# Performance work log

Hardware: AMD Instinct MI355X
Metric: run time of the kernel (lower is better)

The kernel has to match this reference:

```python
import jax, jax.numpy as jnp
from jax import lax

D_MODEL = 1024
BATCH = 2
SEQ = 16384
DEPTH = 2
DEC_BATCH = 32
DEC_SEQ = 2048

HEAD_DIM = 64
A_HEADS = 8
A_WIDTH = A_HEADS * HEAD_DIM
A_PATTERNS = ((128, 1), (512, 4), (2048, 16))
ROPE_THETA = 500000.0
ROPE_DIM = HEAD_DIM // 4
B_HEADS = 4
B_KDIM = 32
B_VDIM = 64
B_QK = B_HEADS * B_KDIM
B_WIDTH = B_HEADS * B_VDIM
B_GATE_RANK = 16
B_GATE_TAU = 16.0
B_CHUNK = 64
C_HEADS = 4
C_DIM = 64
C_WIDTH = C_HEADS * C_DIM
C_CHUNK = 128
RET_THETA = 10000.0
IN_SPLITS = (A_WIDTH, A_WIDTH, A_WIDTH,
             B_QK, B_QK, B_WIDTH, B_WIDTH, 2 * B_GATE_RANK,
             C_WIDTH, C_WIDTH, C_WIDTH, C_WIDTH)
N_IN = 3 * A_WIDTH + 2 * B_QK + 2 * B_WIDTH + 2 * B_GATE_RANK + 4 * C_WIDTH
MIX_WIDTH = A_WIDTH + B_WIDTH + C_WIDTH
D_FF = 4 * D_MODEL
PLE_DIM = 256
EPS = 1e-6
NEG = -1e30


def rmsnorm(x, g):
    xf = x.astype(jnp.float32)
    y = xf * lax.rsqrt(jnp.mean(xf * xf, axis=-1, keepdims=True) + EPS)
    return (y * g.astype(jnp.float32)).astype(x.dtype)


def head_rmsnorm(x, g):
    b, s, h, d = x.shape
    return rmsnorm(x, g.reshape(h, d)).reshape(b, s, h * d)


def rotary(x, pos, rot_dim, theta):
    half = rot_dim // 2
    inv_freq = 1.0 / (theta ** (jnp.arange(half, dtype=jnp.float32) * (2.0 / rot_dim)))
    ang = pos[:, None] * inv_freq[None, :]
    cos = jnp.cos(ang)[None, :, None, :]
    sin = jnp.sin(ang)[None, :, None, :]
    x1 = x[..., :half]
    x2 = x[..., half:rot_dim]
    return jnp.concatenate([x1 * cos - x2 * sin, x2 * cos + x1 * sin, x[..., rot_dim:]], axis=-1)


def banded_attention(q, k, v, radius):
    n, L, h, d = q.shape
    w = radius
    nb = -(-L // w)
    lp = nb * w
    qb = jnp.pad(q, ((0, 0), (0, lp - L), (0, 0), (0, 0))).reshape(n, nb, w, h, d)

    def windows(t):
        tb = jnp.pad(t, ((0, 0), (w, lp - L + w), (0, 0), (0, 0))).reshape(n, nb + 2, w, h, d)
        return jnp.concatenate([tb[:, :-2], tb[:, 1:-1], tb[:, 2:]], axis=2)

    kw = windows(k)
    vw = windows(v)
    qpos = jnp.arange(nb)[:, None] * w + jnp.arange(w)[None, :]
    kpos = jnp.arange(nb)[:, None] * w - w + jnp.arange(3 * w)[None, :]
    rel = qpos[:, :, None] - kpos[:, None, :]
    mask = (jnp.abs(rel) <= radius) & (kpos[:, None, :] >= 0) & (kpos[:, None, :] < L)
    s = jnp.einsum('nbqhd,nbkhd->nbhqk', qb, kw)
    s = jnp.where(mask[None, :, None], s, NEG)
    m = jnp.max(s, axis=-1, keepdims=True)
    p = jnp.exp(s - m)
    den = jnp.sum(p, axis=-1, keepdims=True)
    o = jnp.einsum('nbhqk,nbkhd->nbqhd', p, vw) / jnp.swapaxes(den, 2, 3)
    lse = jnp.swapaxes((m + jnp.log(den))[..., 0], 2, 3)
    return o.reshape(n, lp, h, d)[:, :L], lse.reshape(n, lp, h)[:, :L]


def dilated_attention(q, k, v):
    b, s, h, d = q.shape
    outs = []
    lses = []
    for window, dil in A_PATTERNS:
        radius = window // (2 * dil)
        n_sub = s // dil

        def to_res(t):
            return t.reshape(b, n_sub, dil, h, d).transpose(0, 2, 1, 3, 4).reshape(b * dil, n_sub, h, d)

        o, lse = banded_attention(to_res(q), to_res(k), to_res(v), radius)
        outs.append(o.reshape(b, dil, n_sub, h, d).transpose(0, 2, 1, 3, 4).reshape(b, s, h, d))
        lses.append(lse.reshape(b, dil, n_sub, h).transpose(0, 2, 1, 3).reshape(b, s, h))
    wts = jax.nn.softmax(jnp.stack(lses), axis=0)
    return jnp.einsum('gbsh,gbshd->bshd', wts, jnp.stack(outs))


def gla_chunked(q, k, v, log_a, strict):
    bn, s, h, kd = q.shape
    vd = v.shape[-1]
    c = B_CHUNK
    nc = s // c

    def chunks(t):
        return t.reshape(bn, nc, c, h, t.shape[-1]).transpose(1, 0, 3, 2, 4)

    qc, kc, vc = chunks(q), chunks(k), chunks(v)
    bc = jnp.cumsum(chunks(log_a), axis=3)
    idx = jnp.arange(c)
    mask = (idx[None, :] < idx[:, None]) if strict else (idx[None, :] <= idx[:, None])

    def step(state, inp):
        qt, kt, vt, bt = inp
        inter = jnp.einsum('bhtk,bhkv->bhtv', qt * jnp.exp(bt), state)
        diff = bt[:, :, :, None, :] - bt[:, :, None, :, :]
        decay = jnp.exp(jnp.where(mask[:, :, None], diff, NEG))
        att = jnp.einsum('bhtk,bhsk,bhtsk->bhts', qt, kt, decay)
        intra = jnp.einsum('bhts,bhsv->bhtv', att, vt)
        blast = bt[:, :, -1:, :]
        new_state = jnp.exp(blast[:, :, 0, :])[..., None] * state + jnp.einsum(
            'bhsk,bhsv->bhkv', kt * jnp.exp(blast - bt), vt)
        return new_state, inter + intra

    _, o = lax.scan(step, jnp.zeros((bn, h, kd, vd), jnp.float32), (qc, kc, vc, bc))
    return o.transpose(1, 0, 3, 2, 4).reshape(bn, s, h, vd)


def retention_chunked(q, k, v, log_gamma, strict):
    bn, s, h, d = q.shape
    c = C_CHUNK
    nc = s // c
    qc = q.reshape(bn, nc, c, h, d)
    kc = k.reshape(bn, nc, c, h, d)
    vc = v.reshape(bn, nc, c, h, d)
    idx = jnp.arange(c, dtype=jnp.float32)
    rel = idx[:, None] - idx[None, :]
    mask = (rel > 0) if strict else (rel >= 0)
    dmat = jnp.where(mask[None], jnp.exp(jnp.where(mask, rel, 0.0)[None] * log_gamma[:, None, None]), 0.0)
    scores = jnp.einsum('bnthd,bnshd->bnhts', qc, kc) * dmat[None, None]
    intra = jnp.einsum('bnhts,bnshe->bnthe', scores, vc)
    kdec = jnp.exp((c - 1.0 - idx)[None, :] * log_gamma[:, None])
    chunk_kv = jnp.einsum('bnshd,bnshe,hs->nbhde', kc, vc, kdec)
    chunk_decay = jnp.exp(c * log_gamma)[None, :, None, None]

    def step(r, kv):
        return chunk_decay * r + kv, r

    _, r_prev = lax.scan(step, jnp.zeros((bn, h, d, d), jnp.float32), chunk_kv)
    qdec = jnp.exp((idx + 1.0)[None, :] * log_gamma[:, None])
    inter = jnp.einsum('bnthd,nbhde,ht->bnthe', qc, r_prev, qdec)
    return (intra + inter).reshape(bn, s, h, d)


def rev(t):
    return t[:, ::-1]


def trunk_layer(h, ple, ln_mix, w_in, attn_q_norm, attn_k_norm, gla_gate_up, gla_gate_bias,
                gla_out_norm, ret_decay_raw, ret_out_norm, w_out, ln_mlp, w_mlp_in, w_mlp_out,
                ln_pe, w_pe_gate, w_pe_proj):
    bn, s, _ = h.shape
    dt = h.dtype
    f32 = jnp.float32
    u = rmsnorm(h, ln_mix)
    z = (u @ w_in).astype(f32)
    points = []
    acc = 0
    for width in IN_SPLITS[:-1]:
        acc += width
        points.append(acc)
    aq, ak, av, bq, bk, bv, br, bg, cq, ck, cv, cg = jnp.split(z, points, axis=-1)
    pos = jnp.arange(s, dtype=f32)

    aq = rotary(rmsnorm(aq.reshape(bn, s, A_HEADS, HEAD_DIM), attn_q_norm), pos, ROPE_DIM, ROPE_THETA) * (HEAD_DIM ** -0.5)
    ak = rotary(rmsnorm(ak.reshape(bn, s, A_HEADS, HEAD_DIM), attn_k_norm), pos, ROPE_DIM, ROPE_THETA)
    av = av.reshape(bn, s, A_HEADS, HEAD_DIM)
    o_a = dilated_attention(aq, ak, av).reshape(bn, s, A_WIDTH)

    bq = bq.reshape(bn, s, B_HEADS, B_KDIM) * (B_KDIM ** -0.5)
    bk = bk.reshape(bn, s, B_HEADS, B_KDIM)
    bv = bv.reshape(bn, s, B_HEADS, B_VDIM)
    glr = bg.reshape(bn, s, 2, B_GATE_RANK)
    gate_logits = jnp.einsum('bsjr,jrk->jbsk', glr, gla_gate_up.astype(f32)) + gla_gate_bias.astype(f32)[:, None, None, :]
    log_a = (jax.nn.log_sigmoid(gate_logits) / B_GATE_TAU).reshape(2, bn, s, B_HEADS, B_KDIM)
    o_bf = gla_chunked(bq, bk, bv, log_a[0], False)
    o_bb = rev(gla_chunked(rev(bq), rev(bk), rev(bv), rev(log_a[1]), True))
    o_b = head_rmsnorm(o_bf + o_bb, gla_out_norm) * jax.nn.silu(br)

    cq = rotary(cq.reshape(bn, s, C_HEADS, C_DIM), pos, C_DIM, RET_THETA)
    ck = rotary(ck.reshape(bn, s, C_HEADS, C_DIM), pos, C_DIM, RET_THETA) * (C_DIM ** -0.5)
    cv = cv.reshape(bn, s, C_HEADS, C_DIM)
    log_gamma = jax.nn.log_sigmoid(ret_decay_raw.astype(f32))
    o_cf = retention_chunked(cq, ck, cv, log_gamma[0], False)
    o_cb = rev(retention_chunked(rev(cq), rev(ck), rev(cv), log_gamma[1], True))
    o_c = head_rmsnorm(o_cf + o_cb, ret_out_norm) * jax.nn.silu(cg)

    mix = jnp.concatenate([o_a, o_b, o_c], axis=-1).astype(dt)
    h = h + mix @ w_out

    m = rmsnorm(h, ln_mlp)
    h = h + jnp.square(jax.nn.relu(m @ w_mlp_in)) @ w_mlp_out

    gate = jax.nn.sigmoid(rmsnorm(h, ln_pe) @ w_pe_gate)
    return h + gate * (ple @ w_pe_proj)


def run_trunk(x, p, ln_mix, w_in, attn_q_norm, attn_k_norm, gla_gate_up, gla_gate_bias,
              gla_out_norm, ret_decay_raw, ret_out_norm, w_out, ln_mlp, w_mlp_in, w_mlp_out,
              ln_pe, w_pe_gate, w_pe_proj):
    h = x
    for i in range(DEPTH):
        h = trunk_layer(h, p[i], ln_mix[i], w_in[i], attn_q_norm[i], attn_k_norm[i],
                        gla_gate_up[i], gla_gate_bias[i], gla_out_norm[i], ret_decay_raw[i],
                        ret_out_norm[i], w_out[i], ln_mlp[i], w_mlp_in[i], w_mlp_out[i],
                        ln_pe[i], w_pe_gate[i], w_pe_proj[i])
    return h


def setup_inputs(seed: int = 0) -> dict:
    key = jax.random.key(seed)
    ks = jax.random.split(key, 24)
    f32 = jnp.float32

    def nrm(k, shape, scale):
        return jax.random.normal(k, shape, f32) * scale

    ret_base = jnp.log(2.0 ** (5.0 + jnp.arange(C_HEADS, dtype=f32)) - 1.0)
    return {
        'x_prompt': nrm(ks[0], (BATCH, SEQ, D_MODEL), 1.0),
        'x_sample': nrm(ks[1], (DEC_BATCH, DEC_SEQ, D_MODEL), 1.0),
        'p_prompt': nrm(ks[2], (DEPTH, BATCH, SEQ, PLE_DIM), 1.0),
        'p_sample': nrm(ks[3], (DEPTH, DEC_BATCH, DEC_SEQ, PLE_DIM), 1.0),
        'ln_mix': 1.0 + nrm(ks[4], (DEPTH, D_MODEL), 0.02),
        'w_in': nrm(ks[5], (DEPTH, D_MODEL, N_IN), D_MODEL ** -0.5),
        'attn_q_norm': 1.0 + nrm(ks[6], (DEPTH, HEAD_DIM), 0.02),
        'attn_k_norm': 1.0 + nrm(ks[7], (DEPTH, HEAD_DIM), 0.02),
        'gla_gate_up': nrm(ks[8], (DEPTH, 2, B_GATE_RANK, B_QK), B_GATE_RANK ** -0.5),
        'gla_gate_bias': nrm(ks[9], (DEPTH, 2, B_QK), 0.1),
        'gla_out_norm': 1.0 + nrm(ks[10], (DEPTH, B_WIDTH), 0.02),
        'ret_decay_raw': ret_base[None, None, :] + nrm(ks[11], (DEPTH, 2, C_HEADS), 0.1),
        'ret_out_norm': 1.0 + nrm(ks[12], (DEPTH, C_WIDTH), 0.02),
        'w_out': nrm(ks[13], (DEPTH, MIX_WIDTH, D_MODEL), MIX_WIDTH ** -0.5),
        'ln_mlp': 1.0 + nrm(ks[14], (DEPTH, D_MODEL), 0.02),
        'w_mlp_in': nrm(ks[15], (DEPTH, D_MODEL, D_FF), D_MODEL ** -0.5),
        'w_mlp_out': nrm(ks[16], (DEPTH, D_FF, D_MODEL), D_FF ** -0.5),
        'ln_pe': 1.0 + nrm(ks[17], (DEPTH, D_MODEL), 0.02),
        'w_pe_gate': nrm(ks[18], (DEPTH, D_MODEL, D_MODEL), D_MODEL ** -0.5),
        'w_pe_proj': nrm(ks[19], (DEPTH, PLE_DIM, D_MODEL), PLE_DIM ** -0.5),
# ... rest of the reference not shown
```

## Files before the change

kernel.hip:

```cpp
#include <hip/hip_runtime.h>
#include <hip/hip_cooperative_groups.h>
#include <cstdio>
#include <cstdint>
namespace cg = cooperative_groups;

typedef unsigned short bf16_t;
typedef short bf16x8 __attribute__((ext_vector_type(8)));
typedef float f32x4 __attribute__((ext_vector_type(4)));
typedef unsigned u32x4 __attribute__((ext_vector_type(4)));
typedef unsigned u32x2 __attribute__((ext_vector_type(2)));

constexpr int D = 1024, MG = 32768, NGROUPS = 3, NLAYER = 2;
constexpr int ZW = 3584, DFF = 4096, PLE = 256, NIN = 3360;
constexpr int NTHR = 512;
constexpr int NCH = MG / 64;
constexpr int NCR = MG / 128;
constexpr float EPS = 1e-6f;
constexpr int ZC_AQ = 0, ZC_AK = 512, ZC_AV = 1024, ZC_BQ = 1536, ZC_BK = 1664, ZC_BV = 1792, ZC_BR = 2048,
              ZC_GF = 2304, ZC_GB = 2432, ZC_CQ = 2560, ZC_CK = 2816, ZC_CV = 3072, ZC_CG = 3328;
constexpr size_t WO_IN = 0, WO_OUT = WO_IN + (size_t)ZW * D, WO_MI = WO_OUT + (size_t)D * D, WO_MO = WO_MI + (size_t)DFF * D,
                 WO_PG = WO_MO + (size_t)D * DFF, WO_PP = WO_PG + (size_t)D * D, W_LAYER = WO_PP + (size_t)D * PLE;
constexpr size_t WS_WT = 0;
constexpr size_t WS_TAB = WS_WT + W_LAYER * 2 * NLAYER;
constexpr size_t WS_HB = WS_TAB + (size_t)16384 * 40 * 2 * 4;
constexpr size_t WS_HB1 = WS_HB + (size_t)MG * D * 2;
constexpr size_t WS_SSQ = WS_HB1 + (size_t)MG * D * 2;
constexpr size_t WS_Z = WS_SSQ + (size_t)3 * MG * 16 * 4;
constexpr size_t WS_MIX = WS_Z + (size_t)MG * ZW * 2;
constexpr size_t WS_HID = WS_MIX + (size_t)MG * D * 2;
constexpr size_t WS_PB = WS_HID + (size_t)MG * DFF * 2;
constexpr size_t WS_PLE = WS_PB + (size_t)MG * D * 2;
constexpr size_t WS_GS = WS_PLE + (size_t)NLAYER * MG * PLE * 2;
constexpr size_t WS_GD = WS_GS + (size_t)2 * NCH * 4 * 2048 * 4;
constexpr size_t WS_RS = WS_GD + (size_t)2 * NCH * 4 * 32 * 4;
constexpr size_t WS_BAR = WS_RS + (size_t)2 * NCR * 4 * 4096 * 4;
constexpr size_t WS_END = WS_BAR + 16384;

constexpr int LDS_BYTES = 139264;

extern __shared__ __attribute__((aligned(16))) unsigned char g_lds[];

struct Params {
    const float* x_prompt; const float* x_sample; const float* p_prompt; const float* p_sample;
    const float* ln_mix; const float* w_in; const float* attn_q_norm; const float* attn_k_norm;
    const float* gla_gate_up; const float* gla_gate_bias; const float* gla_out_norm; const float* ret_decay_raw;
    const float* ret_out_norm; const float* w_out; const float* ln_mlp; const float* w_mlp_in; const float* w_mlp_out;
    const float* ln_pe; const float* w_pe_gate; const float* w_pe_proj;
    float* out; unsigned char* ws;
};

typedef float f32x2_t __attribute__((ext_vector_type(2)));
typedef __bf16 bf16x2_t __attribute__((ext_vector_type(2)));
__device__ __forceinline__ unsigned cvt_pk_bf16(float lo, float hi) { const f32x2_t v = {lo, hi}; return __builtin_bit_cast(unsigned, __builtin_convertvector(v, bf16x2_t)); }
__device__ __forceinline__ float bf2f(unsigned short b) { return __uint_as_float(((unsigned)b) << 16); }
__device__ __forceinline__ float bflo(unsigned w) { return __uint_as_float(w << 16); }
__device__ __forceinline__ float bfhi(unsigned w) { return __uint_as_float(w & 0xffff0000u); }
__device__ __forceinline__ bf16x8 pack8(const float (&v)[8]) {
    u32x4 w; w.x = cvt_pk_bf16(v[0], v[1]); w.y = cvt_pk_bf16(v[2], v[3]); w.z = cvt_pk_bf16(v[4], v[5]); w.w = cvt_pk_bf16(v[6], v[7]);
    return __builtin_bit_cast(bf16x8, w);
// ... 173 lines not shown
}
__device__ __forceinline__ float rstd16(const float* ssq, int row0, int lane) {
    const f32x4 q = *(const f32x4*)(ssq + (size_t)(row0 + (lane >> 2)) * 16 + 4 * (lane & 3));
    float s = (q.x + q.y) + (q.z + q.w); s += __shfl_xor(s, 1); s += __shfl_xor(s, 2);
    return rsqrtf(s * (1.0f / D) + EPS);
}
__device__ __forceinline__ float seg_sum16(float s) { return rsum16(s); }
__device__ __forceinline__ void st4_bf16(bf16_t* d, float a, float b, float c, float e) { u32x2 w; w.x = cvt_pk_bf16(a, b); w.y = cvt_pk_bf16(c, e); *(u32x2*)d = w; }

template <class E> __device__ __forceinline__ void epi_rows_generic(const E& e, const float* ep, int wid, int lane, int row0, int bcol) {
    const float rsv = e.begin(row0, lane);
    const int col = bcol + 4 * lane;
    typename E::Ld L[16];
#pragma unroll
    for (int u = 0; u < 16; ++u) L[u] = e.load(row0 + u, col);
#pragma unroll
    for (int u = 0; u < 16; ++u) {
        const f32x4 v = *(const f32x4*)(ep + (wid * 16 + u) * 260 + 4 * lane);
        e.finish(v, L[u], row0 + u, col, lane, __shfl(rsv, 4 * u));
    }
}

struct EpiIn {
    bf16_t* Z; const float* ssq; const float* qn; const float* kn; const float* gbias; const float* tab; int smask;
    __device__ __forceinline__ float rstd_row(int) const { return 0.f; }
    __device__ __forceinline__ void regs(const f32x4 (&)[2][2][4][2], const float*, int, int, int, int, int, int) const {}
    template <int T> __device__ __forceinline__ void rows_t(const float* ep, int wid, int lane, int row0, int bcol) const {
        const float rsv = rstd16(ssq, row0, lane);
        const int col = bcol + 4 * lane, c = col & 63, sl = lane & 15;
        f32x4 gn = {1.f, 1.f, 1.f, 1.f}, bb = {0.f, 0.f, 0.f, 0.f};
        if (T == 0) gn = *(const f32x4*)(qn + c);
        if (T == 1) gn = *(const f32x4*)(kn + c);
        if (T == 4) bb = *(const f32x4*)(gbias + (col - ZC_GF));
        const bool rot = (T <= 1) ? (sl < 4) : true;
        const float sgn = (T <= 1) ? (sl < 2 ? -1.f : 1.f) : (sl < 8 ? -1.f : 1.f);
        const int toff = (T <= 1) ? 2 * (c & 7) : 16 + 2 * (c & 31);
        const float psc = (T == 2) ? ((col >= ZC_BQ && col < ZC_BK) ? 0.17677669529663687f : 1.0f) : (T == 0 ? 0.125f * 1.4426950408889634f : (T == 6 ? 0.125f : 1.0f));
#pragma unroll 1
        for (int i0 = 0; i0 < 16; i0 += 4) {
            f32x4 vv[4], tt0[4], tt1[4];
#pragma unroll
            for (int u = 0; u < 4; ++u) {
                vv[u] = *(const f32x4*)(ep + (wid * 16 + i0 + u) * 260 + 4 * lane);
                if (T == 0 || T == 1 || T == 5 || T == 6) { const float* cs = tab + (size_t)((row0 + i0 + u) & smask) * 80 + toff; tt0[u] = *(const f32x4*)cs; tt1[u] = *(const f32x4*)(cs + 4); }
            }
#pragma unroll
            for (int u = 0; u < 4; ++u) {
            f32x4 v = vv[u];
            const int row = row0 + i0 + u; const float rstd = __shfl(rsv, 4 * (i0 + u));
            bf16_t* dst = Z + (size_t)row * ZW + col;
            if (T == 0 || T == 1 || T == 5 || T == 6) {
                const f32x4 t0 = tt0[u], t1 = tt1[u];
                float r = rstd * psc;
                if (T <= 1) { const float ss = seg_sum16((v.x * v.x + v.y * v.y) + (v.z * v.z + v.w * v.w)); r *= rsqrtf(ss * rstd * rstd * (1.0f / 64) + EPS); }
                v.x *= r * gn.x; v.y *= r * gn.y; v.z *= r * gn.z; v.w *= r * gn.w;
                f32x4 pv;
                if (T <= 1) { pv.x = __shfl_xor(v.x, 2); pv.y = __shfl_xor(v.y, 2); pv.z = __shfl_xor(v.z, 2); pv.w = __shfl_xor(v.w, 2); }
                else        { pv.x = __shfl_xor(v.x, 8); pv.y = __shfl_xor(v.y, 8); pv.z = __shfl_xor(v.z, 8); pv.w = __shfl_xor(v.w, 8); }
                const float nx = v.x * t0.x + sgn * pv.x * t0.y, ny = v.y * t0.z + sgn * pv.y * t0.w, nz = v.z * t1.x + sgn * pv.z * t1.y, nw = v.w * t1.z + sgn * pv.w * t1.w;
                st4_bf16(dst, rot ? nx : v.x, rot ? ny : v.y, rot ? nz : v.z, rot ? nw : v.w);
            } else if (T == 4) {
                float x[4] = {v.x * rstd + bb.x, v.y * rstd + bb.y, v.z * rstd + bb.z, v.w * rstd + bb.w}; unsigned short hb[4];
#pragma unroll
                for (int k = 0; k < 4; ++k) { const float ls = fminf(x[k], 0.f) - __logf(1.0f + __expf(-fabsf(x[k]))); const _Float16 hv = (_Float16)(ls * 0.0625f); hb[k] = __builtin_bit_cast(unsigned short, hv); }
                u32x2 w; w.x = hb[0] | ((unsigned)hb[1] << 16); w.y = hb[2] | ((unsigned)hb[3] << 16);
                *(u32x2*)dst = w;
            } else {
                const float sc = rstd * psc;
                st4_bf16(dst, v.x * sc, v.y * sc, v.z * sc, v.w * sc);
            }
            }
        }
    }
// ... 173 lines not shown
            }
    }
    bf16_t* PL = (bf16_t*)(p.ws + WS_PLE);
    for (int l = 0; l < NLAYER; ++l) {
        const float* src = (g == 0) ? p.p_prompt + (size_t)l * MG * PLE : p.p_sample + ((size_t)l * 2 * MG + (size_t)(g - 1) * MG) * PLE;
        bf16_t* dst = PL + (size_t)l * MG * PLE;
        const size_t stride = (size_t)gridDim.x * NTHR * 8;
        for (size_t e = (size_t)(blockIdx.x * NTHR + tid) * 8; e < (size_t)MG * PLE; e += 4 * stride) {
            f32x4 a[4][2];
#pragma unroll
            for (int u = 0; u < 4; ++u) if (e + u * stride < (size_t)MG * PLE) { a[u][0] = *(const f32x4*)(src + e + u * stride); a[u][1] = *(const f32x4*)(src + e + u * stride + 4); }
#pragma unroll
            for (int u = 0; u < 4; ++u) if (e + u * stride < (size_t)MG * PLE) { u32x4 w; w.x = cvt_pk_bf16(a[u][0].x, a[u][0].y); w.y = cvt_pk_bf16(a[u][0].z, a[u][0].w); w.z = cvt_pk_bf16(a[u][1].x, a[u][1].y); w.w = cvt_pk_bf16(a[u][1].z, a[u][1].w);
                *(u32x4*)(dst + e + u * stride) = w; }
        }
    }
}

struct AttnLd { bf16x8 ka0, ka1, kb0, kb1; u32x4 v0, v1, v2, v3; };
__device__ __forceinline__ void attn_geom(int f, int r, int n0, int& dsh, int& cb) {
    const int p = f < 12 ? 0 : (f < 18 ? 1 : 2); const int i2 = f - (p == 0 ? 0 : (p == 1 ? 12 : 18));
    dsh = 2 * p; cb = (r >> dsh) + (16 >> dsh) * n0 - 64 + 32 * i2;
}
__device__ __forceinline__ AttnLd attn_load(const bf16_t* __restrict__ zq, int S, int head, int r, int n0, int lane, int f) {
    int dsh, cb; attn_geom(f, r, n0, dsh, cb);
    const int qi = lane & 15, g = lane >> 4, rd = r & ((1 << dsh) - 1), ncls = S >> dsh;
    const int cA = cb + 8 * (qi >> 2) + (qi & 3), cB = cA + 4;
    const int cAc = min(max(cA, 0), ncls - 1), cBc = min(max(cB, 0), ncls - 1);
    const bf16_t* kA = zq + (size_t)(rd + (cAc << dsh)) * ZW + ZC_AK + head * 64 + 8 * g;
    const bf16_t* kB = zq + (size_t)(rd + (cBc << dsh)) * ZW + ZC_AK + head * 64 + 8 * g;
    AttnLd L;
    L.ka0 = *(const bf16x8*)kA; L.ka1 = *(const bf16x8*)(kA + 32); L.kb0 = *(const bf16x8*)kB; L.kb1 = *(const bf16x8*)(kB + 32);
    const int cv0 = cb + (lane >> 3);
    const bf16_t* vb = zq + ZC_AV + head * 64 + 8 * (lane & 7);
    L.v0 = *(const u32x4*)(vb + (size_t)(rd + (min(max(cv0, 0), ncls - 1) << dsh)) * ZW);
    L.v1 = *(const u32x4*)(vb + (size_t)(rd + (min(max(cv0 + 8, 0), ncls - 1) << dsh)) * ZW);
    L.v2 = *(const u32x4*)(vb + (size_t)(rd + (min(max(cv0 + 16, 0), ncls - 1) << dsh)) * ZW);
    L.v3 = *(const u32x4*)(vb + (size_t)(rd + (min(max(cv0 + 24, 0), ncls - 1) << dsh)) * ZW);
    return L;
}
__device__ __forceinline__ bf16x8 attn_softmax_step(const f32x4& sA, const f32x4& sB, int cb, int cq, int ncls, int g, float& m, float& lsum, f32x4 (&O)[4]) {
    float s[8]; bool ok[8];
    const int c0v = cb + 8 * g, d0 = c0v - cq + 64;
#pragma unroll
    for (int j = 0; j < 8; ++j) {
        ok[j] = ((unsigned)(c0v + j) < (unsigned)ncls) && ((unsigned)(d0 + j) <= 128u);
        s[j] = ok[j] ? (j < 4 ? sA[j] : sB[j - 4]) : -__builtin_inff(); }
    float mx = fmaxf(fmaxf(fmaxf(s[0], s[1]), fmaxf(s[2], s[3])), fmaxf(fmaxf(s[4], s[5]), fmaxf(s[6], s[7])));
    mx = xmax32(xmax16(mx));
    const float mn = fmaxf(m, mx), alpha = __builtin_amdgcn_exp2f(m - mn);
    m = mn;
    float pj[8], ps_ = 0.f;
#pragma unroll
    for (int j = 0; j < 8; ++j) { pj[j] = __builtin_amdgcn_exp2f(s[j] - mn); ps_ += pj[j]; }
    lsum = lsum * alpha + ps_;
#pragma unroll
    for (int nbk = 0; nbk < 4; ++nbk) O[nbk] *= alpha;
    return pack8(pj);
}
__device__ __forceinline__ void attn_lds_step(const bf16_t* Kt, const bf16_t* Vt, int rowb, const bf16x8& q0, const bf16x8& q1, int cb, int cq, int ncls,
                                              int qi, int g, float& m, float& lsum, f32x4 (&O)[4]) {
    const bf16_t* kA = Kt + (rowb + 8 * (qi >> 2) + (qi & 3)) * 72 + 8 * g;
    const bf16x8 ka0 = *(const bf16x8*)kA, ka1 = *(const bf16x8*)(kA + 32), kb0 = *(const bf16x8*)(kA + 4 * 72), kb1 = *(const bf16x8*)(kA + 4 * 72 + 32);
    f32x4 sA = {0.f, 0.f, 0.f, 0.f}, sB = {0.f, 0.f, 0.f, 0.f};
    sA = MFMA16(ka0, q0, sA); sA = MFMA16(ka1, q1, sA);
    sB = MFMA16(kb0, q0, sB); sB = MFMA16(kb1, q1, sB);
    const bf16x8 P = attn_softmax_step(sA, sB, cb, cq, ncls, g, m, lsum, O);
#pragma unroll
    for (int nbk = 0; nbk < 4; ++nbk) O[nbk] = MFMA16(gather8(Vt + (rowb + 8 * g) * 68 + 16 * nbk, 68, qi), P, O[nbk]);
}
template <int NROWS>
__device__ __forceinline__ void attn_stage(const bf16_t* __restrict__ zq, int head, bf16_t* Kt, bf16_t* Vt, int c0, int ncls, int rd, int dsh, int tid) {
    constexpr int IT = (NROWS * 16 + NTHR - 1) / NTHR;
    u32x4 v[IT];
#pragma unroll
    for (int u = 0; u < IT; ++u) { const int idx = min(tid + u * NTHR, NROWS * 16 - 1);
        const int i = idx >> 4, ch = idx & 15, isv = ch >> 3, c8 = ch & 7; const int c = min(max(c0 + i, 0), ncls - 1);
        v[u] = *(const u32x4*)(zq + (size_t)(rd + (c << dsh)) * ZW + (isv ? ZC_AV : ZC_AK) + head * 64 + 8 * c8); }
#pragma unroll
    for (int u = 0; u < IT; ++u) { const int idx = min(tid + u * NTHR, NROWS * 16 - 1);
        const int i = idx >> 4, ch = idx & 15, isv = ch >> 3, c8 = ch & 7;
        bf16_t* d = isv ? (Vt + i * 68 + 8 * c8) : (Kt + i * 72 + 8 * c8);
        *(u32x2*)d = (u32x2){v[u].x, v[u].y}; *(u32x2*)(d + 4) = (u32x2){v[u].z, v[u].w}; }
}
__device__ __forceinline__ void attn_item(const bf16_t* __restrict__ Z, bf16_t* __restrict__ MIX, int S, int it) {
    const int tid = opaque_tid();
    __syncthreads();
    const int wave = tid >> 6, lane = tid & 63, qi = lane & 15, g = lane >> 4;
    const int nblk = S >> 8;
    const int pb = it % nblk; const int t1 = it / nblk; const int head = t1 & 7, seq = t1 >> 3;
    const int P0 = pb * 256, n0 = pb * 16;
    const bf16_t* zq = Z + (size_t)seq * S * ZW;
    bf16_t* Kt = (bf16_t*)g_lds;
    bf16_t* Vt = (bf16_t*)(g_lds + 57600);
    bf16_t* Vs = (bf16_t*)g_lds + wave * (32 * 68);
    int rt[2]; rt[0] = 4 * (wave >> 1) + (wave & 1); rt[1] = rt[0] + 2;
    bf16x8 q0[2], q1[2]; float m[2] = {-1e30f, -1e30f}, lsum[2] = {0.f, 0.f}; f32x4 O[2][4] = {};
#pragma unroll
    for (int ti = 0; ti < 2; ++ti) { const bf16_t* qp = zq + (size_t)(P0 + rt[ti] + 16 * qi) * ZW + ZC_AQ + head * 64 + 8 * g; q0[ti] = *(const bf16x8*)qp; q1[ti] = *(const bf16x8*)(qp + 32); }
    {
        bf16_t* Vs1 = Vs + 8 * (32 * 68);
        AttnLd cur0 = attn_load(zq, S, head, rt[0], n0, lane, 18), cur1 = attn_load(zq, S, head, rt[1], n0, lane, 18);
#pragma unroll 1
        for (int f = 18; f < 23; ++f) {
            const AttnLd nxt0 = attn_load(zq, S, head, rt[0], n0, lane, f < 22 ? f + 1 : 22), nxt1 = attn_load(zq, S, head, rt[1], n0, lane, f < 22 ? f + 1 : 22);
            const int cb = n0 - 64 + 32 * (f - 18), ncls = S >> 4, cq = n0 + qi;
            f32x4 sA0 = {0.f, 0.f, 0.f, 0.f}, sB0 = {0.f, 0.f, 0.f, 0.f}, sA1 = {0.f, 0.f, 0.f, 0.f}, sB1 = {0.f, 0.f, 0.f, 0.f};
            sA0 = MFMA16(cur0.ka0, q0[0], sA0); sA1 = MFMA16(cur1.ka0, q0[1], sA1); sB0 = MFMA16(cur0.kb0, q0[0], sB0); sB1 = MFMA16(cur1.kb0, q0[1], sB1);
            sA0 = MFMA16(cur0.ka1, q1[0], sA0); sA1 = MFMA16(cur1.ka1, q1[1], sA1); sB0 = MFMA16(cur0.kb1, q1[0], sB0); sB1 = MFMA16(cur1.kb1, q1[1], sB1);
            LDS_FENCE();
            { bf16_t* d = Vs + (lane >> 3) * 68 + 8 * (lane & 7);
              *(u32x2*)d = (u32x2){cur0.v0.x, cur0.v0.y}; *(u32x2*)(d + 4) = (u32x2){cur0.v0.z, cur0.v0.w};
              *(u32x2*)(d + 8 * 68) = (u32x2){cur0.v1.x, cur0.v1.y}; *(u32x2*)(d + 8 * 68 + 4) = (u32x2){cur0.v1.z, cur0.v1.w};
              *(u32x2*)(d + 16 * 68) = (u32x2){cur0.v2.x, cur0.v2.y}; *(u32x2*)(d + 16 * 68 + 4) = (u32x2){cur0.v2.z, cur0.v2.w};
              *(u32x2*)(d + 24 * 68) = (u32x2){cur0.v3.x, cur0.v3.y}; *(u32x2*)(d + 24 * 68 + 4) = (u32x2){cur0.v3.z, cur0.v3.w};
              d = Vs1 + (lane >> 3) * 68 + 8 * (lane & 7);
              *(u32x2*)d = (u32x2){cur1.v0.x, cur1.v0.y}; *(u32x2*)(d + 4) = (u32x2){cur1.v0.z, cur1.v0.w};
              *(u32x2*)(d + 8 * 68) = (u32x2){cur1.v1.x, cur1.v1.y}; *(u32x2*)(d + 8 * 68 + 4) = (u32x2){cur1.v1.z, cur1.v1.w};
              *(u32x2*)(d + 16 * 68) = (u32x2){cur1.v2.x, cur1.v2.y}; *(u32x2*)(d + 16 * 68 + 4) = (u32x2){cur1.v2.z, cur1.v2.w};
              *(u32x2*)(d + 24 * 68) = (u32x2){cur1.v3.x, cur1.v3.y}; *(u32x2*)(d + 24 * 68 + 4) = (u32x2){cur1.v3.z, cur1.v3.w}; }
            const bf16x8 P0_ = attn_softmax_step(sA0, sB0, cb, cq, ncls, g, m[0], lsum[0], O[0]);
            const bf16x8 P1_ = attn_softmax_step(sA1, sB1, cb, cq, ncls, g, m[1], lsum[1], O[1]);
            LDS_FENCE();
#pragma unroll
            for (int nbk = 0; nbk < 4; ++nbk) { O[0][nbk] = MFMA16(gather8(Vs + (8 * g) * 68 + 16 * nbk, 68, qi), P0_, O[0][nbk]); O[1][nbk] = MFMA16(gather8(Vs1 + (8 * g) * 68 + 16 * nbk, 68, qi), P1_, O[1][nbk]); }
            cur0 = nxt0; cur1 = nxt1;
        }
        LDS_FENCE();
    }
    __syncthreads();
    attn_stage<400>(zq, head, Kt, Vt, P0 - 64, S, 0, 0, tid);
    __syncthreads();
#pragma unroll 1
    for (int i2 = 0; i2 < 12; ++i2) {
        attn_lds_step(Kt, Vt, rt[0] + 32 * i2, q0[0], q1[0], P0 + rt[0] - 64 + 32 * i2, P0 + rt[0] + 16 * qi, S, qi, g, m[0], lsum[0], O[0]);
        attn_lds_step(Kt, Vt, rt[1] + 32 * i2, q0[1], q1[1], P0 + rt[1] - 64 + 32 * i2, P0 + rt[1] + 16 * qi, S, qi, g, m[1], lsum[1], O[1]);
    }
#pragma unroll
    for (int rho = 0; rho < 2; ++rho) {
        __syncthreads();
        attn_stage<200>(zq, head, Kt, Vt, (P0 >> 2) - 64, S >> 2, 2 * rho, 2, tid);
        attn_stage<200>(zq, head, Kt + 200 * 72, Vt + 200 * 68, (P0 >> 2) - 64, S >> 2, 2 * rho + 1, 2, tid);
        __syncthreads();
        const int r = rt[rho], cls = (r & 3) - 2 * rho, c0 = (P0 >> 2) + (r >> 2);
#pragma unroll 2
        for (int i2 = 0; i2 < 6; ++i2)
            attn_lds_step(Kt + cls * 200 * 72, Vt + cls * 200 * 68, (r >> 2) + 32 * i2, q0[rho], q1[rho], c0 - 64 + 32 * i2, c0 + 4 * qi, S >> 2, qi, g, m[rho], lsum[rho], O[rho]);
    }
#pragma unroll
    for (int ti = 0; ti < 2; ++ti) {
        float l = lsum[ti]; l = xsum32(xsum16(l));
        const float inv = 1.0f / l;
        bf16_t* op = MIX + ((size_t)seq * S + P0 + rt[ti] + 16 * qi) * D + head * 64 + 4 * g;
#pragma unroll
        for (int nbk = 0; nbk < 4; ++nbk) st4_bf16(op + 16 * nbk, O[ti][nbk].x * inv, O[ti][nbk].y * inv, O[ti][nbk].z * inv, O[ti][nbk].w * inv);
    }
    __syncthreads();
}

__device__ __forceinline__ float h2f(unsigned short b) { return (float)__builtin_bit_cast(_Float16, b); }

template <int NROWS>
__device__ __forceinline__ void stage_v4(const bf16_t* __restrict__ Z, size_t tok0, int zc, bf16_t* Vt) {
    const int tid = opaque_tid();
    constexpr int IT = NROWS * 32 / NTHR;
// ... 178 lines not shown
    bf16_t* dst = RS + (((size_t)dir * NCR + ci) * 4 + head) * 4096;
#pragma unroll
    for (int ebi = 0; ebi < 2; ++ebi)
#pragma unroll
        for (int db = 0; db < 4; ++db) st4_bf16(dst + (16 * (2 * eh + ebi) + qi) * 64 + 16 * db + 4 * g, acc[ebi][db].x, acc[ebi][db].y, acc[ebi][db].z, acc[ebi][db].w);
    __syncthreads();
}

__device__ __forceinline__ void ret3_item(const bf16_t* __restrict__ Z, const bf16_t* __restrict__ RS, bf16_t* __restrict__ MIX, const float* __restrict__ rnorm, const float* __restrict__ lgam, int ci) {
    const int tid = opaque_tid();
    __syncthreads();
    const int wave = tid >> 6, lane = tid & 63, qi = lane & 15, g = lane >> 4;
    const size_t tok0 = (size_t)ci * 128;
    bf16_t* Vt = (bf16_t*)g_lds;
    stage_v4<128>(Z, tok0, ZC_CV, Vt);
    __syncthreads();
    const int h = wave >> 1;
    const float lg0 = lgam[h], lg1 = lgam[4 + h];
    const bf16_t* rF = RS + (((size_t)0 * NCR + ci) * 4 + h) * 4096; const bf16_t* rB = RS + (((size_t)1 * NCR + ci) * 4 + h) * 4096;
    bf16x8 RF[4][2], RB[4][2];
#pragma unroll
    for (int eb = 0; eb < 4; ++eb) { const bf16_t* pf = rF + (16 * eb + qi) * 64 + 8 * g; const bf16_t* pb = rB + (16 * eb + qi) * 64 + 8 * g;
        RF[eb][0] = *(const bf16x8*)pf; RF[eb][1] = *(const bf16x8*)(pf + 32); RB[eb][0] = *(const bf16x8*)pb; RB[eb][1] = *(const bf16x8*)(pb + 32); }
#pragma unroll 1
    for (int tbi = 0; tbi < 4; ++tbi) {
        const int t = 16 * (4 * (wave & 1) + tbi) + qi;
        const bf16_t* qp = Z + (tok0 + t) * ZW + ZC_CQ + h * 64 + 8 * g;
        const bf16x8 q0 = *(const bf16x8*)qp, q1 = *(const bf16x8*)(qp + 32);
        f32x4 aI[4] = {}, aF[4] = {}, aB[4] = {};
#pragma unroll
        for (int eb = 0; eb < 4; ++eb) {
            aF[eb] = MFMA16(RF[eb][0], q0, aF[eb]); aF[eb] = MFMA16(RF[eb][1], q1, aF[eb]);
            aB[eb] = MFMA16(RB[eb][0], q0, aB[eb]); aB[eb] = MFMA16(RB[eb][1], q1, aB[eb]);
        }
#pragma unroll 1
        for (int sg = 0; sg < 4; ++sg) {
            f32x4 sc[2];
#pragma unroll
            for (int blk = 0; blk < 2; ++blk) {
                const int s = 32 * sg + 8 * (qi >> 2) + (qi & 3) + 4 * blk;
                const bf16_t* kp = Z + (tok0 + s) * ZW + ZC_CK + h * 64 + 8 * g;
                f32x4 z4 = {0.f, 0.f, 0.f, 0.f};
                z4 = MFMA16(*(const bf16x8*)kp, q0, z4); z4 = MFMA16(*(const bf16x8*)(kp + 32), q1, z4); sc[blk] = z4;
            }
            float pj[8];
#pragma unroll
            for (int j = 0; j < 8; ++j) { const int s = 32 * sg + 8 * g + j; const int dd = t - s;
                const float dec = (dd >= 0) ? __expf(lg0 * (float)dd) : __expf(lg1 * (float)(-dd));
                pj[j] = (j < 4 ? sc[0][j] : sc[1][j - 4]) * dec; }
            const bf16x8 P = pack8(pj);
#pragma unroll
            for (int eb = 0; eb < 4; ++eb) aI[eb] = MFMA16(gather8(Vt + ((size_t)h * 128 + 32 * sg + 8 * g) * 68 + 16 * eb , 68, qi), P, aI[eb]);
        }
        const float wf = __expf(lg0 * (float)(t + 1)), wb = __expf(lg1 * (float)(128 - t));
        float ss = 0.f;
#pragma unroll
        for (int eb = 0; eb < 4; ++eb) { aI[eb] = aI[eb] + aF[eb] * wf + aB[eb] * wb;
            ss += (aI[eb].x * aI[eb].x + aI[eb].y * aI[eb].y) + (aI[eb].z * aI[eb].z + aI[eb].w * aI[eb].w); }
        ss = xsum32(xsum16(ss));
        const float rn = rsqrtf(ss * (1.0f / 64) + EPS);
        u32x2 gw4[4]; f32x4 gn4[4];
#pragma unroll
        for (int eb = 0; eb < 4; ++eb) { const int e = 16 * eb + 4 * g; gw4[eb] = *(const u32x2*)(Z + (tok0 + t) * ZW + ZC_CG + h * 64 + e); gn4[eb] = *(const f32x4*)(rnorm + h * 64 + e); }
#pragma unroll
        for (int eb = 0; eb < 4; ++eb) { const int e = 16 * eb + 4 * g;
            const u32x2 gw = gw4[eb]; const f32x4 gn = gn4[eb];
            const float b0 = bflo(gw.x), b1 = bfhi(gw.x), b2 = bflo(gw.y), b3 = bfhi(gw.y);
            const float o0 = aI[eb].x * rn * gn.x * (b0 / (1.f + __expf(-b0))), o1 = aI[eb].y * rn * gn.y * (b1 / (1.f + __expf(-b1)));
            const float o2 = aI[eb].z * rn * gn.z * (b2 / (1.f + __expf(-b2))), o3 = aI[eb].w * rn * gn.w * (b3 / (1.f + __expf(-b3)));
            u32x2 w; w.x = cvt_pk_bf16(o0, o1); w.y = cvt_pk_bf16(o2, o3);
            *(u32x2*)(MIX + (tok0 + t) * D + 768 + h * 64 + e) = w; }
    }
    __syncthreads();
}

__device__ __forceinline__ void phase_scan(bf16_t* __restrict__ GS, const float* __restrict__ GD, bf16_t* __restrict__ RS, const float* __restrict__ lgam, int S) {
    const int tid = opaque_tid();
    const int lgn = (S == 16384) ? 1 : 4, nseq = 1 << lgn, ncg = S / 64, ncr = S / 128;
    const int gtid = blockIdx.x * NTHR + tid, gth = gridDim.x * NTHR;
    const int n_gla = 2 * nseq * 4 * 1024, n_ret = 2 * nseq * 4 * 2048;
    constexpr int SB_ = 16;
// ... 94 lines not shown
            const unsigned tg = og / nx;
            if (og + 1u == (tg + 1u) * nx) xb_add(&bar[XB_TOPGEN], 1u);
            else XB_SPIN(xb_ld(&bar[XB_TOPGEN]) == tg, bar);
            __builtin_amdgcn_fence(__ATOMIC_ACQUIRE, "agent");
            xb_add(&bar[XB_XGEN(b.x)], 1u);
            asm volatile("s_waitcnt vmcnt(0)" ::: "memory");
        } else {
            XB_SPIN(xb_ld(&bar[XB_XGEN(b.x)]) == gen, bar);
            __builtin_amdgcn_fence(__ATOMIC_ACQUIRE, "agent");
            asm volatile("s_waitcnt vmcnt(0)" ::: "memory");
        }
    }
    __syncthreads();
}

__global__ void __launch_bounds__(NTHR, 2) fwd_mega(Params p) {
    cg::grid_group grid = cg::this_grid();
    unsigned char* ws = p.ws;
    bf16_t* WT = (bf16_t*)(ws + WS_WT); const float* tab = (const float*)(ws + WS_TAB);
    bf16_t* HB0 = (bf16_t*)(ws + WS_HB); bf16_t* HB1 = (bf16_t*)(ws + WS_HB1);
    float* SSQ0 = (float*)(ws + WS_SSQ); float* SSQ1 = SSQ0 + (size_t)MG * 16; float* SSQ2 = SSQ1 + (size_t)MG * 16;
    bf16_t* Z = (bf16_t*)(ws + WS_Z); bf16_t* MIX = (bf16_t*)(ws + WS_MIX); bf16_t* HID = (bf16_t*)(ws + WS_HID);
    bf16_t* PB = (bf16_t*)(ws + WS_PB); bf16_t* PL = (bf16_t*)(ws + WS_PLE);
    bf16_t* GS = (bf16_t*)(ws + WS_GS); float* GD = (float*)(ws + WS_GD); bf16_t* RS = (bf16_t*)(ws + WS_RS);
    float* lgam = (float*)(g_lds + LDS_BYTES - 64);

#ifndef NO_P0
    phase_weights(p);
#endif
    unsigned* barw = (unsigned*)(ws + WS_BAR);
    volatile LAS unsigned* bst = (volatile LAS unsigned*)(g_lds + LDS_BYTES - 32);
    if (blockIdx.x == 0) for (int i = threadIdx.x; i < XCD_BAR_WORDS; i += NTHR) barw[i] = 0u;
    if (threadIdx.x < 2) bst[threadIdx.x] = 0u;
    grid.sync();
    const XcdBarrier xb = xcd_barrier_post(barw, bst);
#pragma unroll 1
    for (int g = 0; g < NGROUPS; ++g) {
        const int S = (g == 0) ? 16384 : 2048;
        float* H = p.out + (size_t)g * MG * D;
#ifndef NO_PI
        phase_init(p, g);
#endif
        xcd_barrier(xb);
#pragma unroll 1
        for (int l = 0; l < NLAYER; ++l) {
            const bf16_t* W = WT + (size_t)l * W_LAYER;
            { const int t8 = opaque_tid(); if (t8 < 8) { const float x = p.ret_decay_raw[l * 8 + t8]; lgam[t8] = fminf(x, 0.f) - __logf(1.0f + __expf(-fabsf(x))); } }
            __syncthreads();
            { EpiIn e{Z, SSQ0, p.attn_q_norm + l * 64, p.attn_k_norm + l * 64, p.gla_gate_bias + l * 256, tab, S - 1};
#ifndef NO_P1
#ifndef REP_P1
#define REP_P1 1
#endif
              gemm_phase(HB0, D, W + WO_IN, D, MG, ZW, D, e);
#if REP_P1 > 1
              xcd_barrier(xb); gemm_phase(HB0, D, W + WO_IN, D, MG, ZW, D, e);
#endif
#endif
 }
            xcd_barrier(xb);
#ifndef REP_MIX
#define REP_MIX 1
#endif
            for (int rep_mix = 0; rep_mix < REP_MIX; ++rep_mix) {
            { const int nA = 1024, nG = NCH, nR = 2 * NCR;
#ifndef NO_AT
              if ((gridDim.x & 7) == 0) {
                  const int per = nA / 8, slots = gridDim.x / 8;
                  for (int k = blockIdx.x / 8; k < per; k += slots) attn_item(Z, MIX, S, per * (blockIdx.x & 7) + k);
              } else { for (int it = blockIdx.x; it < nA; it += gridDim.x) attn_item(Z, MIX, S, it); }
#endif
              for (int it = nA + blockIdx.x; it < nA + nG + nR; it += gridDim.x) {
#ifndef NO_G1
                  if (it >= nA && it < nA + nG) gla1_item(Z, GS, GD, it - nA);
#endif
#ifndef NO_R1
                  if (it >= nA + nG) ret1_item(Z, RS, lgam, it - nA - nG);
#endif
              } }
            xcd_barrier(xb);
#ifndef NO_P3
            phase_scan(GS, GD, RS, lgam, S);
#endif
            xcd_barrier(xb);
            { for (int it = blockIdx.x; it < NCH + NCR; it += gridDim.x) {
#ifndef NO_G3
                  if (it < NCH) gla3_item(Z, GS, MIX, p.gla_out_norm + l * 256, it);
#endif
#ifndef NO_R3
                  if (it >= NCH) ret3_item(Z, RS, MIX, p.ret_out_norm + l * 256, lgam, it - NCH);
#endif
              } }
            xcd_barrier(xb);
// ... 48 lines not shown
```

Measured before the change: 8.230 ms.

## Write attention K/V to head-major buffers and hoist retention keys into registers

The input-projection epilogue now writes attention K and V heads into separate head-major contiguous buffers (64 elements per row) instead of the wide Z matrix. The attention loads then read dense 128-byte rows rather than rows strided by the full projection width, which should improve cache-line use for the dilated gathers. Separately, the retention item preloads its chunk keys into registers once per wave and folds the inter-chunk state contributions into the accumulator up front. The attention item index decode is also changed to shifts. This costs extra workspace and register pressure, and the V columns of Z for attention are no longer written.

```diff
diff --git a/kernel.hip b/kernel.hip
--- a/kernel.hip
+++ b/kernel.hip
@@ -34,7 +34,9 @@
 constexpr size_t WS_GD = WS_GS + (size_t)2 * NCH * 4 * 2048 * 4;
 constexpr size_t WS_RS = WS_GD + (size_t)2 * NCH * 4 * 32 * 4;
 constexpr size_t WS_BAR = WS_RS + (size_t)2 * NCR * 4 * 4096 * 4;
-constexpr size_t WS_END = WS_BAR + 16384;
+constexpr size_t WS_KA = WS_BAR + 16384;
+constexpr size_t WS_VA = WS_KA + (size_t)8 * MG * 64 * 2;
+constexpr size_t WS_END = WS_VA + (size_t)8 * MG * 64 * 2;
 
 constexpr int LDS_BYTES = 139264;
 
@@ -254,7 +256,7 @@
 }
 
 struct EpiIn {
-    bf16_t* Z; const float* ssq; const float* qn; const float* kn; const float* gbias; const float* tab; int smask;
+    bf16_t* Z; const float* ssq; const float* qn; const float* kn; const float* gbias; const float* tab; int smask; bf16_t* KA; bf16_t* VA;
     __device__ __forceinline__ float rstd_row(int) const { return 0.f; }
     __device__ __forceinline__ void regs(const f32x4 (&)[2][2][4][2], const float*, int, int, int, int, int, int) const {}
     template <int T> __device__ __forceinline__ void rows_t(const float* ep, int wid, int lane, int row0, int bcol) const {
@@ -281,6 +283,8 @@
             f32x4 v = vv[u];
             const int row = row0 + i0 + u; const float rstd = __shfl(rsv, 4 * (i0 + u));
             bf16_t* dst = Z + (size_t)row * ZW + col;
+            if (T == 1) dst = KA + ((size_t)((col - ZC_AK) >> 6) * MG + row) * 64 + c;
+            if (T == 2 && col >= ZC_AV && col < ZC_BQ) dst = VA + ((size_t)((col - ZC_AV) >> 6) * MG + row) * 64 + c;
             if (T == 0 || T == 1 || T == 5 || T == 6) {
                 const f32x4 t0 = tt0[u], t1 = tt1[u];
                 float r = rstd * psc;
@@ -500,21 +504,21 @@
     const int p = f < 12 ? 0 : (f < 18 ? 1 : 2); const int i2 = f - (p == 0 ? 0 : (p == 1 ? 12 : 18));
     dsh = 2 * p; cb = (r >> dsh) + (16 >> dsh) * n0 - 64 + 32 * i2;
 }
-__device__ __forceinline__ AttnLd attn_load(const bf16_t* __restrict__ zq, int S, int head, int r, int n0, int lane, int f) {
+__device__ __forceinline__ AttnLd attn_load(const bf16_t* __restrict__ ka, const bf16_t* __restrict__ va, int S, int r, int n0, int lane, int f) {
     int dsh, cb; attn_geom(f, r, n0, dsh, cb);
     const int qi = lane & 15, g = lane >> 4, rd = r & ((1 << dsh) - 1), ncls = S >> dsh;
     const int cA = cb + 8 * (qi >> 2) + (qi & 3), cB = cA + 4;
     const int cAc = min(max(cA, 0), ncls - 1), cBc = min(max(cB, 0), ncls - 1);
-    const bf16_t* kA = zq + (size_t)(rd + (cAc << dsh)) * ZW + ZC_AK + head * 64 + 8 * g;
-    const bf16_t* kB = zq + (size_t)(rd + (cBc << dsh)) * ZW + ZC_AK + head * 64 + 8 * g;
+    const bf16_t* kA = ka + (size_t)(rd + (cAc << dsh)) * 64 + 8 * g;
+    const bf16_t* kB = ka + (size_t)(rd + (cBc << dsh)) * 64 + 8 * g;
     AttnLd L;
     L.ka0 = *(const bf16x8*)kA; L.ka1 = *(const bf16x8*)(kA + 32); L.kb0 = *(const bf16x8*)kB; L.kb1 = *(const bf16x8*)(kB + 32);
     const int cv0 = cb + (lane >> 3);
-    const bf16_t* vb = zq + ZC_AV + head * 64 + 8 * (lane & 7);
-    L.v0 = *(const u32x4*)(vb + (size_t)(rd + (min(max(cv0, 0), ncls - 1) << dsh)) * ZW);
-    L.v1 = *(const u32x4*)(vb + (size_t)(rd + (min(max(cv0 + 8, 0), ncls - 1) << dsh)) * ZW);
-    L.v2 = *(const u32x4*)(vb + (size_t)(rd + (min(max(cv0 + 16, 0), ncls - 1) << dsh)) * ZW);
-    L.v3 = *(const u32x4*)(vb + (size_t)(rd + (min(max(cv0 + 24, 0), ncls - 1) << dsh)) * ZW);
+    const bf16_t* vb = va + 8 * (lane & 7);
+    L.v0 = *(const u32x4*)(vb + (size_t)(rd + (min(max(cv0, 0), ncls - 1) << dsh)) * 64);
+    L.v1 = *(const u32x4*)(vb + (size_t)(rd + (min(max(cv0 + 8, 0), ncls - 1) << dsh)) * 64);
+    L.v2 = *(const u32x4*)(vb + (size_t)(rd + (min(max(cv0 + 16, 0), ncls - 1) << dsh)) * 64);
+    L.v3 = *(const u32x4*)(vb + (size_t)(rd + (min(max(cv0 + 24, 0), ncls - 1) << dsh)) * 64);
     return L;
 }
 __device__ __forceinline__ bf16x8 attn_softmax_step(const f32x4& sA, const f32x4& sB, int cb, int cq, int ncls, int g, float& m, float& lsum, f32x4 (&O)[4]) {
@@ -548,27 +552,28 @@
     for (int nbk = 0; nbk < 4; ++nbk) O[nbk] = MFMA16(gather8(Vt + (rowb + 8 * g) * 68 + 16 * nbk, 68, qi), P, O[nbk]);
 }
 template <int NROWS>
-__device__ __forceinline__ void attn_stage(const bf16_t* __restrict__ zq, int head, bf16_t* Kt, bf16_t* Vt, int c0, int ncls, int rd, int dsh, int tid) {
+__device__ __forceinline__ void attn_stage(const bf16_t* __restrict__ ka, const bf16_t* __restrict__ va, bf16_t* Kt, bf16_t* Vt, int c0, int ncls, int rd, int dsh, int tid) {
     constexpr int IT = (NROWS * 16 + NTHR - 1) / NTHR;
     u32x4 v[IT];
 #pragma unroll
     for (int u = 0; u < IT; ++u) { const int idx = min(tid + u * NTHR, NROWS * 16 - 1);
         const int i = idx >> 4, ch = idx & 15, isv = ch >> 3, c8 = ch & 7; const int c = min(max(c0 + i, 0), ncls - 1);
-        v[u] = *(const u32x4*)(zq + (size_t)(rd + (c << dsh)) * ZW + (isv ? ZC_AV : ZC_AK) + head * 64 + 8 * c8); }
+        v[u] = *(const u32x4*)((isv ? va : ka) + (size_t)(rd + (c << dsh)) * 64 + 8 * c8); }
 #pragma unroll
     for (int u = 0; u < IT; ++u) { const int idx = min(tid + u * NTHR, NROWS * 16 - 1);
         const int i = idx >> 4, ch = idx & 15, isv = ch >> 3, c8 = ch & 7;
         bf16_t* d = isv ? (Vt + i * 68 + 8 * c8) : (Kt + i * 72 + 8 * c8);
         *(u32x2*)d = (u32x2){v[u].x, v[u].y}; *(u32x2*)(d + 4) = (u32x2){v[u].z, v[u].w}; }
 }
-__device__ __forceinline__ void attn_item(const bf16_t* __restrict__ Z, bf16_t* __restrict__ MIX, int S, int it) {
+__device__ __forceinline__ void attn_item(const bf16_t* __restrict__ Z, const bf16_t* __restrict__ KA, const bf16_t* __restrict__ VA, bf16_t* __restrict__ MIX, int S, int it) {
     const int tid = opaque_tid();
     __syncthreads();
     const int wave = tid >> 6, lane = tid & 63, qi = lane & 15, g = lane >> 4;
-    const int nblk = S >> 8;
-    const int pb = it % nblk; const int t1 = it / nblk; const int head = t1 & 7, seq = t1 >> 3;
+    const int lgb = (S == 16384) ? 6 : 3;
+    const int pb = it & ((1 << lgb) - 1); const int t1 = it >> lgb; const int head = t1 & 7, seq = t1 >> 3;
     const int P0 = pb * 256, n0 = pb * 16;
     const bf16_t* zq = Z + (size_t)seq * S * ZW;
+    const bf16_t* ka = KA + ((size_t)head * MG + (size_t)seq * S) * 64; const bf16_t* va = VA + ((size_t)head * MG + (size_t)seq * S) * 64;
     bf16_t* Kt = (bf16_t*)g_lds;
     bf16_t* Vt = (bf16_t*)(g_lds + 57600);
     bf16_t* Vs = (bf16_t*)g_lds + wave * (32 * 68);
@@ -578,10 +583,10 @@
     for (int ti = 0; ti < 2; ++ti) { const bf16_t* qp = zq + (size_t)(P0 + rt[ti] + 16 * qi) * ZW + ZC_AQ + head * 64 + 8 * g; q0[ti] = *(const bf16x8*)qp; q1[ti] = *(const bf16x8*)(qp + 32); }
     {
         bf16_t* Vs1 = Vs + 8 * (32 * 68);
-        AttnLd cur0 = attn_load(zq, S, head, rt[0], n0, lane, 18), cur1 = attn_load(zq, S, head, rt[1], n0, lane, 18);
+        AttnLd cur0 = attn_load(ka, va, S, rt[0], n0, lane, 18), cur1 = attn_load(ka, va, S, rt[1], n0, lane, 18);
 #pragma unroll 1
         for (int f = 18; f < 23; ++f) {
-            const AttnLd nxt0 = attn_load(zq, S, head, rt[0], n0, lane, f < 22 ? f + 1 : 22), nxt1 = attn_load(zq, S, head, rt[1], n0, lane, f < 22 ? f + 1 : 22);
+            const AttnLd nxt0 = attn_load(ka, va, S, rt[0], n0, lane, f < 22 ? f + 1 : 22), nxt1 = attn_load(ka, va, S, rt[1], n0, lane, f < 22 ? f + 1 : 22);
             const int cb = n0 - 64 + 32 * (f - 18), ncls = S >> 4, cq = n0 + qi;
             f32x4 sA0 = {0.f, 0.f, 0.f, 0.f}, sB0 = {0.f, 0.f, 0.f, 0.f}, sA1 = {0.f, 0.f, 0.f, 0.f}, sB1 = {0.f, 0.f, 0.f, 0.f};
             sA0 = MFMA16(cur0.ka0, q0[0], sA0); sA1 = MFMA16(cur1.ka0, q0[1], sA1); sB0 = MFMA16(cur0.kb0, q0[0], sB0); sB1 = MFMA16(cur1.kb0, q0[1], sB1);
@@ -607,7 +612,7 @@
         LDS_FENCE();
     }
     __syncthreads();
-    attn_stage<400>(zq, head, Kt, Vt, P0 - 64, S, 0, 0, tid);
+    attn_stage<400>(ka, va, Kt, Vt, P0 - 64, S, 0, 0, tid);
     __syncthreads();
 #pragma unroll 1
     for (int i2 = 0; i2 < 12; ++i2) {
@@ -617,8 +622,8 @@
 #pragma unroll
     for (int rho = 0; rho < 2; ++rho) {
         __syncthreads();
-        attn_stage<200>(zq, head, Kt, Vt, (P0 >> 2) - 64, S >> 2, 2 * rho, 2, tid);
-        attn_stage<200>(zq, head, Kt + 200 * 72, Vt + 200 * 68, (P0 >> 2) - 64, S >> 2, 2 * rho + 1, 2, tid);
+        attn_stage<200>(ka, va, Kt, Vt, (P0 >> 2) - 64, S >> 2, 2 * rho, 2, tid);
+        attn_stage<200>(ka, va, Kt + 200 * 72, Vt + 200 * 68, (P0 >> 2) - 64, S >> 2, 2 * rho + 1, 2, tid);
         __syncthreads();
         const int r = rt[rho], cls = (r & 3) - 2 * rho, c0 = (P0 >> 2) + (r >> 2);
 #pragma unroll 2
@@ -843,26 +848,33 @@
 #pragma unroll
     for (int eb = 0; eb < 4; ++eb) { const bf16_t* pf = rF + (16 * eb + qi) * 64 + 8 * g; const bf16_t* pb = rB + (16 * eb + qi) * 64 + 8 * g;
         RF[eb][0] = *(const bf16x8*)pf; RF[eb][1] = *(const bf16x8*)(pf + 32); RB[eb][0] = *(const bf16x8*)pb; RB[eb][1] = *(const bf16x8*)(pb + 32); }
+    bf16x8 KF[4][2][2];
+#pragma unroll
+    for (int sg = 0; sg < 4; ++sg)
+#pragma unroll
+        for (int blk = 0; blk < 2; ++blk) { const int s = 32 * sg + 8 * (qi >> 2) + (qi & 3) + 4 * blk;
+            const bf16_t* kp = Z + (tok0 + s) * ZW + ZC_CK + h * 64 + 8 * g; KF[sg][blk][0] = *(const bf16x8*)kp; KF[sg][blk][1] = *(const bf16x8*)(kp + 32); }
 #pragma unroll 1
     for (int tbi = 0; tbi < 4; ++tbi) {
         const int t = 16 * (4 * (wave & 1) + tbi) + qi;
         const bf16_t* qp = Z + (tok0 + t) * ZW + ZC_CQ + h * 64 + 8 * g;
         const bf16x8 q0 = *(const bf16x8*)qp, q1 = *(const bf16x8*)(qp + 32);
-        f32x4 aI[4] = {}, aF[4] = {}, aB[4] = {};
-#pragma unroll
-        for (int eb = 0; eb < 4; ++eb) {
-            aF[eb] = MFMA16(RF[eb][0], q0, aF[eb]); aF[eb] = MFMA16(RF[eb][1], q1, aF[eb]);
-            aB[eb] = MFMA16(RB[eb][0], q0, aB[eb]); aB[eb] = MFMA16(RB[eb][1], q1, aB[eb]);
-        }
-#pragma unroll 1
+        f32x4 aI[4];
+        { const float wf = __expf(lg0 * (float)(t + 1)), wb = __expf(lg1 * (float)(128 - t));
+#pragma unroll
+          for (int eb = 0; eb < 4; ++eb) {
+              f32x4 aF = {0.f, 0.f, 0.f, 0.f}, aB = {0.f, 0.f, 0.f, 0.f};
+              aF = MFMA16(RF[eb][0], q0, aF); aF = MFMA16(RF[eb][1], q1, aF);
+              aB = MFMA16(RB[eb][0], q0, aB); aB = MFMA16(RB[eb][1], q1, aB);
+              aI[eb] = aF * wf + aB * wb;
+          } }
+#pragma unroll
         for (int sg = 0; sg < 4; ++sg) {
             f32x4 sc[2];
 #pragma unroll
             for (int blk = 0; blk < 2; ++blk) {
-                const int s = 32 * sg + 8 * (qi >> 2) + (qi & 3) + 4 * blk;
-                const bf16_t* kp = Z + (tok0 + s) * ZW + ZC_CK + h * 64 + 8 * g;
                 f32x4 z4 = {0.f, 0.f, 0.f, 0.f};
-                z4 = MFMA16(*(const bf16x8*)kp, q0, z4); z4 = MFMA16(*(const bf16x8*)(kp + 32), q1, z4); sc[blk] = z4;
+                z4 = MFMA16(KF[sg][blk][0], q0, z4); z4 = MFMA16(KF[sg][blk][1], q1, z4); sc[blk] = z4;
             }
             float pj[8];
 #pragma unroll
@@ -873,11 +885,9 @@
 #pragma unroll
             for (int eb = 0; eb < 4; ++eb) aI[eb] = MFMA16(gather8(Vt + ((size_t)h * 128 + 32 * sg + 8 * g) * 68 + 16 * eb , 68, qi), P, aI[eb]);
         }
-        const float wf = __expf(lg0 * (float)(t + 1)), wb = __expf(lg1 * (float)(128 - t));
         float ss = 0.f;
 #pragma unroll
-        for (int eb = 0; eb < 4; ++eb) { aI[eb] = aI[eb] + aF[eb] * wf + aB[eb] * wb;
-            ss += (aI[eb].x * aI[eb].x + aI[eb].y * aI[eb].y) + (aI[eb].z * aI[eb].z + aI[eb].w * aI[eb].w); }
+        for (int eb = 0; eb < 4; ++eb) ss += (aI[eb].x * aI[eb].x + aI[eb].y * aI[eb].y) + (aI[eb].z * aI[eb].z + aI[eb].w * aI[eb].w);
         ss = xsum32(xsum16(ss));
         const float rn = rsqrtf(ss * (1.0f / 64) + EPS);
         u32x2 gw4[4]; f32x4 gn4[4];
@@ -1018,6 +1028,7 @@
     float* SSQ0 = (float*)(ws + WS_SSQ); float* SSQ1 = SSQ0 + (size_t)MG * 16; float* SSQ2 = SSQ1 + (size_t)MG * 16;
     bf16_t* Z = (bf16_t*)(ws + WS_Z); bf16_t* MIX = (bf16_t*)(ws + WS_MIX); bf16_t* HID = (bf16_t*)(ws + WS_HID);
     bf16_t* PB = (bf16_t*)(ws + WS_PB); bf16_t* PL = (bf16_t*)(ws + WS_PLE);
+    bf16_t* KA = (bf16_t*)(ws + WS_KA); bf16_t* VA = (bf16_t*)(ws + WS_VA);
     bf16_t* GS = (bf16_t*)(ws + WS_GS); float* GD = (float*)(ws + WS_GD); bf16_t* RS = (bf16_t*)(ws + WS_RS);
     float* lgam = (float*)(g_lds + LDS_BYTES - 64);
 
@@ -1043,7 +1054,7 @@
             const bf16_t* W = WT + (size_t)l * W_LAYER;
             { const int t8 = opaque_tid(); if (t8 < 8) { const float x = p.ret_decay_raw[l * 8 + t8]; lgam[t8] = fminf(x, 0.f) - __logf(1.0f + __expf(-fabsf(x))); } }
             __syncthreads();
-            { EpiIn e{Z, SSQ0, p.attn_q_norm + l * 64, p.attn_k_norm + l * 64, p.gla_gate_bias + l * 256, tab, S - 1};
+            { EpiIn e{Z, SSQ0, p.attn_q_norm + l * 64, p.attn_k_norm + l * 64, p.gla_gate_bias + l * 256, tab, S - 1, KA, VA};
 #ifndef NO_P1
 #ifndef REP_P1
 #define REP_P1 1
@@ -1063,8 +1074,8 @@
 #ifndef NO_AT
               if ((gridDim.x & 7) == 0) {
                   const int per = nA / 8, slots = gridDim.x / 8;
-                  for (int k = blockIdx.x / 8; k < per; k += slots) attn_item(Z, MIX, S, per * (blockIdx.x & 7) + k);
-              } else { for (int it = blockIdx.x; it < nA; it += gridDim.x) attn_item(Z, MIX, S, it); }
+                  for (int k = blockIdx.x / 8; k < per; k += slots) attn_item(Z, KA, VA, MIX, S, per * (blockIdx.x & 7) + k);
+              } else { for (int it = blockIdx.x; it < nA; it += gridDim.x) attn_item(Z, KA, VA, MIX, S, it); }
 #endif
               for (int it = nA + blockIdx.x; it < nA + nG + nR; it += gridDim.x) {
 #ifndef NO_G1
```

Result: no change. 8.172 ms (-0.7%).
